# Kernel tuning notes

Hardware: AMD Instinct MI355X
Metric: run time of the kernel (lower is better)

## Reference

```python
"""Hybrid autoregressive decoder trunk with parallel head groups.

Each of DEPTH layers: h = RMSNorm(x); one combined input projection of h whose
columns are partitioned among three head groups (multi-head latent attention with
decoupled rotary key, differential attention with ALiBi, RWKV-7 time mixing) plus
a SiLU gate path of the full mixing width. Each group output is multiplied by its
slice of SiLU(gate); the groups are concatenated, mapped by one output projection
and added to the residual stream. A final RMSNorm closes the trunk.

Inputs:  x (BATCH, SEQ, D_MODEL) float32, positions (SEQ,) int32, per-layer
         weights stacked on a leading DEPTH axis (RWKV value-residual weights on a
         leading DEPTH-1 axis, used by layers 1..DEPTH-1).
Output:  (BATCH, SEQ, D_MODEL).
"""
import math
import jax, jax.numpy as jnp
from jax import lax
import numpy as np

D_MODEL = 1024
BATCH = 16
SEQ = 2048
DEPTH = 2

F32 = jnp.float32
D_MIX = D_MODEL
NORM_EPS = 1e-6
Q_BLOCK = 128
MLA_HEADS = 6
MLA_NOPE = 64
MLA_ROPE = 32
MLA_V = 64
MLA_Q_RANK = 256
MLA_KV_RANK = 128
ROPE_THETA = 10000.0
MLA_W = MLA_HEADS * MLA_V
DIFF_HEADS = 4
DIFF_DH = 32
DIFF_W = DIFF_HEADS * 2 * DIFF_DH
DIFF_SUBLN_EPS = 1e-5
RW_HEADS = 6
RW_N = 64
RW_W = RW_HEADS * RW_N
RW_DECAY_RANK = 64
RW_AAA_RANK = 64
RW_MV_RANK = 32
RW_GN_EPS = 64e-5
RW_SHIFT_BASE = 3 * RW_W + RW_DECAY_RANK + RW_AAA_RANK
C_BASE = MLA_Q_RANK + MLA_KV_RANK + MLA_ROPE + 3 * DIFF_W + D_MIX + RW_SHIFT_BASE


def _split(t, sizes):
    return jnp.split(t, np.cumsum(sizes).tolist(), axis=-1)


def _rmsnorm(x, g, eps=NORM_EPS):
    xf = x.astype(F32)
    y = xf * lax.rsqrt(jnp.mean(xf * xf, axis=-1, keepdims=True) + eps) * g.astype(F32)
    return y.astype(x.dtype)


def _rope(t, positions):
    half = t.shape[-1] // 2
    inv = ROPE_THETA ** (-jnp.arange(half, dtype=F32) / half)
    ang = positions.astype(F32)[:, None] * inv[None, :]
    cos = jnp.cos(ang)[None, :, None, :]
    sin = jnp.sin(ang)[None, :, None, :]
    t = t.astype(F32)
    t1, t2 = t[..., :half], t[..., half:]
    return jnp.concatenate([t1 * cos - t2 * sin, t1 * sin + t2 * cos], axis=-1)


def _causal_mask(q0, kend):
    q_idx = q0 + jnp.arange(Q_BLOCK)
    k_idx = jnp.arange(kend)
    return k_idx[None, :] <= q_idx[:, None]


def _alibi_slopes(n):
    return 2.0 ** (-8.0 * jnp.arange(1, n + 1, dtype=F32) / n)


def _mla_branch(cq, ckv, kpe, positions, g_q, g_kv, w_uq, w_ukv):
    B, S, _ = cq.shape
    dt = cq.dtype
    q = (_rmsnorm(cq, g_q) @ w_uq).reshape(B, S, MLA_HEADS, MLA_NOPE + MLA_ROPE)
    kv = (_rmsnorm(ckv, g_kv) @ w_ukv).reshape(B, S, MLA_HEADS, MLA_NOPE + MLA_V)
    q_nope, q_pe = q[..., :MLA_NOPE], q[..., MLA_NOPE:]
    k_nope, v = kv[..., :MLA_NOPE], kv[..., MLA_NOPE:]
    q_pe = _rope(q_pe, positions)
    k_pe = jnp.broadcast_to(_rope(kpe[:, :, None, :], positions), (B, S, MLA_HEADS, MLA_ROPE))
    q = jnp.concatenate([q_nope.astype(F32), q_pe], axis=-1).transpose(0, 2, 1, 3)
    k = jnp.concatenate([k_nope.astype(F32), k_pe], axis=-1).transpose(0, 2, 1, 3)
    v = v.astype(F32).transpose(0, 2, 1, 3)
    scale = (MLA_NOPE + MLA_ROPE) ** -0.5
    outs = []
    for q0 in range(0, S, Q_BLOCK):
        kend = q0 + Q_BLOCK
        s = jnp.einsum('bhqd,bhkd->bhqk', q[:, :, q0:kend], k[:, :, :kend]) * scale
        s = jnp.where(_causal_mask(q0, kend), s, -jnp.inf)
        p = jax.nn.softmax(s, axis=-1)
        outs.append(jnp.einsum('bhqk,bhkd->bhqd', p, v[:, :, :kend]))
    o = jnp.concatenate(outs, axis=2)
    return o.transpose(0, 2, 1, 3).reshape(B, S, MLA_W).astype(dt)


def _diff_branch(q, k, v, positions, lam, g_sub, layer):
    B, S, _ = q.shape
    dt = q.dtype
    q = q.astype(F32).reshape(B, S, DIFF_HEADS, 2, DIFF_DH).transpose(0, 2, 3, 1, 4)
    k = k.astype(F32).reshape(B, S, DIFF_HEADS, 2, DIFF_DH).transpose(0, 2, 3, 1, 4)
    v = v.astype(F32).reshape(B, S, DIFF_HEADS, 2 * DIFF_DH).transpose(0, 2, 1, 3)
    lam = lam.astype(F32)
    lam_init = 0.8 - 0.6 * math.exp(-0.3 * (layer + 1))
    lam_full = jnp.exp(jnp.sum(lam[0] * lam[1])) - jnp.exp(jnp.sum(lam[2] * lam[3])) + lam_init
    slopes = _alibi_slopes(DIFF_HEADS)[None, :, None, None, None]
    pos = positions.astype(F32)
    scale = DIFF_DH ** -0.5
    outs = []
    for q0 in range(0, S, Q_BLOCK):
        kend = q0 + Q_BLOCK
        s = jnp.einsum('bhmqd,bhmkd->bhmqk', q[:, :, :, q0:kend], k[:, :, :, :kend]) * scale
        dist = jnp.abs(pos[q0:kend, None] - pos[None, :kend])
        s = s - slopes * dist
        s = jnp.where(_causal_mask(q0, kend), s, -jnp.inf)
        p = jax.nn.softmax(s, axis=-1)
        a = p[:, :, 0] - lam_full * p[:, :, 1]
        outs.append(jnp.einsum('bhqk,bhkd->bhqd', a, v[:, :, :kend]))
    o = jnp.concatenate(outs, axis=2)
    o = _rmsnorm(o, g_sub, DIFF_SUBLN_EPS) * (1.0 - lam_init)
    return o.transpose(0, 2, 1, 3).reshape(B, S, DIFF_W).astype(dt)


def _wkv7_scan(r, w, k, v, a, b):
    B, S, H, N = r.shape

    def step(state, inp):
        r_t, w_t, k_t, v_t, a_t, b_t = inp
        sa = jnp.einsum('bhvk,bhk->bhv', state, a_t)
        state = (state * w_t[:, :, None, :] + sa[..., None] * b_t[:, :, None, :]
                 + v_t[..., None] * k_t[:, :, None, :])
        return state, jnp.einsum('bhvk,bhk->bhv', state, r_t)

    xs = tuple(jnp.moveaxis(t, 1, 0) for t in (r, w, k, v, a, b))
    _, ys = lax.scan(step, jnp.zeros((B, H, N, N), F32), xs)
    return jnp.moveaxis(ys, 0, 1)


def _rwkv7_branch(p, mu, w0, w2, a0, a2, k_k, k_a, r_k, ln_w, ln_b, v_first, v0, v2):
    B, S, _ = p.shape
    dt = p.dtype
    p = p.astype(F32)
    prev = jnp.pad(p, ((0, 0), (1, 0), (0, 0)))[:, :S]
    xs = p + (prev - p) * mu.astype(F32)
    r, k, v, hw, ha, hv = _split(xs, [RW_W, RW_W, RW_W, RW_DECAY_RANK, RW_AAA_RANK])
    w = -jax.nn.softplus(-(w0 + jnp.tanh(hw) @ w2)) - 0.5
    a = jax.nn.sigmoid(a0 + ha @ a2)
    if v_first is None:
        v_first = v
    else:
        v = v + (v_first - v) * jax.nn.sigmoid(v0 + hv @ v2)
    heads = lambda t: t.reshape(B, S, RW_HEADS, RW_N)
    kk = heads(k * k_k)
    kk = kk / jnp.maximum(jnp.sqrt(jnp.sum(kk * kk, axis=-1, keepdims=True)), 1e-12)
    k = k * (1.0 + (a - 1.0) * k_a)
    r, k, v, a = heads(r), heads(k), heads(v), heads(a)
    decay = jnp.exp(-jnp.exp(heads(w)))
    y = _wkv7_scan(r, decay, k, v, -kk, kk * a)
    mean = jnp.mean(y, axis=-1, keepdims=True)
    var = jnp.mean(jnp.square(y - mean), axis=-1, keepdims=True)
    y = ((y - mean) * lax.rsqrt(var + RW_GN_EPS) * ln_w.reshape(RW_HEADS, RW_N)
         + ln_b.reshape(RW_HEADS, RW_N))
    y = y + jnp.sum(r * k * r_k, axis=-1, keepdims=True) * v
    return y.reshape(B, S, RW_W).astype(dt), v_first


def setup_inputs(seed: int = 0) -> dict:
    key = jax.random.key(seed)
    ks = iter(jax.random.split(key, 32))
    normal = lambda shape, scale: jax.random.normal(next(ks), shape, F32) * scale
    gain = lambda shape: 1.0 + normal(shape, 0.02)
    uniform = lambda shape, lo, hi: jax.random.uniform(next(ks), shape, F32, lo, hi)
    L, Lv = DEPTH, DEPTH - 1
    x = normal((BATCH, SEQ, D_MODEL), 1.0)
    offset = jax.random.randint(next(ks), (), 0, 4096, dtype=jnp.int32)
    positions = offset + jnp.arange(SEQ, dtype=jnp.int32)
    return {
        'x': x,
        'positions': positions,
        'pre_g': gain((L, D_MODEL)),
        'w_in': normal((L, D_MODEL, C_BASE), D_MODEL ** -0.5),
        'w_in_vres': normal((Lv, D_MODEL, RW_MV_RANK), D_MODEL ** -0.5),
        'w_out': normal((L, D_MIX, D_MODEL), D_MIX ** -0.5),
        'mla_gq': gain((L, MLA_Q_RANK)),
        'mla_gkv': gain((L, MLA_KV_RANK)),
        'mla_wuq': normal((L, MLA_Q_RANK, MLA_HEADS * (MLA_NOPE + MLA_ROPE)), MLA_Q_RANK ** -0.5),
        'mla_wukv': normal((L, MLA_KV_RANK, MLA_HEADS * (MLA_NOPE + MLA_V)), MLA_KV_RANK ** -0.5),
        'diff_lam': normal((L, 4, DIFF_DH), 0.1),
        'diff_gsub': gain((L, 2 * DIFF_DH)),
        'rw_mu': uniform((L, RW_SHIFT_BASE), 0.0, 1.0),
        'rw_mu_vres': uniform((Lv, RW_MV_RANK), 0.0, 1.0),
        'rw_w0': uniform((L, RW_W), -6.0, -1.0),
        'rw_w2': normal((L, RW_DECAY_RANK, RW_W), RW_DECAY_RANK ** -0.5),
        'rw_a0': normal((L, RW_W), 0.1),
        'rw_a2': normal((L, RW_AAA_RANK, RW_W), RW_AAA_RANK ** -0.5),
        'rw_v0': 1.0 + normal((Lv, RW_W), 0.1),
        'rw_v2': normal((Lv, RW_MV_RANK, RW_W), RW_MV_RANK ** -0.5),
        'rw_kk': 0.85 + normal((L, RW_W), 0.02),
        'rw_ka': gain((L, RW_W)),
        'rw_rk': normal((L, RW_HEADS, RW_N), 0.1),
        'rw_lnw': gain((L, RW_W)),
        'rw_lnb': normal((L, RW_W), 0.02),
        'final_g': gain((D_MODEL,)),
    }


def reference(x, positions, pre_g, w_in, w_in_vres, w_out, mla_gq, mla_gkv, mla_wuq, mla_wukv,
              diff_lam, diff_gsub, rw_mu, rw_mu_vres, rw_w0, rw_w2, rw_a0, rw_a2, rw_v0, rw_v2,
              rw_kk, rw_ka, rw_rk, rw_lnw, rw_lnb, final_g):
    v_first = None
    for layer in range(DEPTH):
        h = _rmsnorm(x, pre_g[layer])
        if layer == 0:
            w_comb, mu = w_in[0], rw_mu[0]
            v0, v2 = None, None
        else:
            w_comb = jnp.concatenate([w_in[layer], w_in_vres[layer - 1]], axis=1)
            mu = jnp.concatenate([rw_mu[layer], rw_mu_vres[layer - 1]], axis=0)
            v0, v2 = rw_v0[layer - 1], rw_v2[layer - 1]
        proj = h @ w_comb
        cq, ckv, kpe, dq, dk, dv, gate, rw = _split(
            proj, [MLA_Q_RANK, MLA_KV_RANK, MLA_ROPE, DIFF_W, DIFF_W, DIFF_W, D_MIX])
        o_mla = _mla_branch(cq, ckv, kpe, positions, mla_gq[layer], mla_gkv[layer],
                            mla_wuq[layer], mla_wukv[layer])
        o_diff = _diff_branch(dq, dk, dv, positions, diff_lam[layer], diff_gsub[layer], layer)
        o_rw, v_first = _rwkv7_branch(rw, mu, rw_w0[layer], rw_w2[layer], rw_a0[layer], rw_a2[layer],
                                      rw_kk[layer], rw_ka[layer], rw_rk[layer], rw_lnw[layer],
                                      rw_lnb[layer], v_first, v0, v2)
        g_mla, g_diff, g_rw = _split(gate, [MLA_W, DIFF_W])
        mixed = jnp.concatenate([o_mla * jax.nn.silu(g_mla), o_diff * jax.nn.silu(g_diff),
                                 o_rw * jax.nn.silu(g_rw)], axis=-1)
        x = x + mixed @ w_out[layer]
    return _rmsnorm(x, final_g)
```

## Files before the change

### kernel.hip

```cpp
#include <hip/hip_runtime.h>
#include <hip/hip_cooperative_groups.h>
#include <cstdio>
#include <cstdint>
namespace cg = cooperative_groups;

#ifndef PROBE
#define PROBE 0
#endif
#ifndef MK_LAUNCHES
#define MK_LAUNCHES 1
#endif

typedef unsigned short bf16_t;
typedef short bf16x8 __attribute__((ext_vector_type(8)));
typedef float f32x4 __attribute__((ext_vector_type(4)));
#define DI __device__ __forceinline__

constexpr int NB = 16, SEQ = 2048, T = NB * SEQ, DM = 1024;
constexpr int NP = 3584;
constexpr int LDPA = 1536;
constexpr int LDPB = 1728;
constexpr int NPHASE = 9;
constexpr int NTH = 256;
constexpr int NSCAN = 192, NMLA = 96 * 16, NDIFF = 64 * 32, NATT = NMLA + NDIFF;
// ... 74 lines not shown
    for (int ni = 0; ni < 4; ++ni) acc[mi][ni] = (f32x4){0.f, 0.f, 0.f, 0.f};
  const int nk = K >> 6;
  for (int kt = 0; kt < nk; ++kt) {
    __syncthreads();
    *(uint4*)(sA + sr * 72 + skc * 8) = ra0; *(uint4*)(sA + (sr + 32) * 72 + skc * 8) = ra1;
    if (MI == 4) { *(uint4*)(sA + (sr + 64) * 72 + skc * 8) = ra2; *(uint4*)(sA + (sr + 96) * 72 + skc * 8) = ra3; }
    *(uint4*)(sB + sr * 72 + skc * 8) = rb0; *(uint4*)(sB + (sr + 32) * 72 + skc * 8) = rb1; *(uint4*)(sB + (sr + 64) * 72 + skc * 8) = rb2; *(uint4*)(sB + (sr + 96) * 72 + skc * 8) = rb3;
    __syncthreads();
    if (kt + 1 < nk) G_LOAD((kt + 1) * 64);
#pragma unroll
    for (int ks = 0; ks < 2; ++ks) {
      bf16x8 af[MI], bfr[4];
#pragma unroll
      for (int mi = 0; mi < MI; ++mi) af[mi] = *(const bf16x8*)(sA + (wm * 16 * MI + mi * 16 + lr) * 72 + ks * 32 + g * 8);
#pragma unroll
      for (int ni = 0; ni < 4; ++ni) bfr[ni] = *(const bf16x8*)(sB + (wn * 64 + ni * 16 + lr) * 72 + ks * 32 + g * 8);
#pragma unroll
      for (int mi = 0; mi < MI; ++mi)
#pragma unroll
        for (int ni = 0; ni < 4; ++ni) acc[mi][ni] = MFMA16(bfr[ni], af[mi], acc[mi][ni]);
    }
  }
#pragma unroll
  for (int mi = 0; mi < MI; ++mi)
#pragma unroll
    for (int ni = 0; ni < 4; ++ni) epi(row0 + wm * 16 * MI + mi * 16 + lr, col0 + wn * 64 + ni * 16 + 4 * g, acc[mi][ni]);
#undef G_LOAD
}

struct EpiRoute {
  bf16_t* pA; bf16_t* pB; bf16_t* VtD; int ncols;
  DI void operator()(int row, int col, f32x4 v) const {
    if (col >= ncols) return;
    if (col < 416) store4bf(pB + (size_t)row * LDPB + col, v);
    else if (col < 928) store4bf(pA + (size_t)row * LDPA + (col - 416), v);
    else if (col < 1184) {
      const int c = col - 928, h = c >> 6, dv = c & 63, b = row >> 11, s = row & 2047;
      bf16_t* q = VtD + ((size_t)((b * 4 + h) * 64 + dv)) * 2048 + s;
      q[0] = (bf16_t)f2bf(v[0]); q[2048] = (bf16_t)f2bf(v[1]); q[4096] = (bf16_t)f2bf(v[2]); q[6144] = (bf16_t)f2bf(v[3]);
    }
    else if (col < 2208) store4bf(pA + (size_t)row * LDPA + 512 + (col - 1184), v);
    else store4bf(pB + (size_t)row * LDPB + 416 + (col - 2208), v);
  }
};
struct EpiQ {
  bf16_t* Qm; const float* rs; int row0;
  DI void operator()(int row, int col, f32x4 v) const {
    if (col >= 576) return;
    const float r = rs[row - row0]; v = v * r;
    store4bf(Qm + (size_t)row * 576 + col, v);
  }
};
struct EpiKV {
  bf16_t* Km; bf16_t* VtM; const float* rs; int row0;
  DI void operator()(int row, int col, f32x4 v) const {
    const float r = rs[row - row0]; v = v * r;
    const int head = col >> 7, c = col & 127;
    if (c < 64) store4bf(Km + (size_t)row * 576 + head * 96 + c, v);
    else {
      const int b = row >> 11, s = row & 2047;
      bf16_t* q = VtM + ((size_t)((b * 6 + head) * 64 + (c - 64))) * 2048 + s;
      q[0] = (bf16_t)f2bf(v[0]); q[2048] = (bf16_t)f2bf(v[1]); q[4096] = (bf16_t)f2bf(v[2]); q[6144] = (bf16_t)f2bf(v[3]);
    }
  }
};
struct EpiW {
  bf16_t* wbuf; const float* w0;
  DI void operator()(int row, int col, f32x4 v) const {
    f32x4 o;
#pragma unroll
    for (int i = 0; i < 4; ++i) { const float val = v[i] + w0[col + i]; const float wv = -__logf(1.f + fexp(-val)) - 0.5f; o[i] = -fexp(wv); }
    store4bf(wbuf + (size_t)row * 384 + col, o);
  }
};
struct EpiA {
  bf16_t* abuf; bf16_t* kbuf; const float* a0; const float* ka;
  DI void operator()(int row, int col, f32x4 v) const {
    f32x4 kr = load4bf(kbuf + (size_t)row * 384 + col), a, kn;
#pragma unroll
    for (int i = 0; i < 4; ++i) { a[i] = sigm(v[i] + a0[col + i]); kn[i] = kr[i] * (1.f + (a[i] - 1.f) * ka[col + i]); }
    store4bf(abuf + (size_t)row * 384 + col, a);
    store4bf(kbuf + (size_t)row * 384 + col, kn);
  }
};
struct EpiV {
  bf16_t* vbuf; const bf16_t* pB; const float* v0; const float* mu;
  DI void operator()(int row, int col, f32x4 v) const {
    const int s = row & 2047;
    f32x4 p = load4bf(pB + (size_t)row * LDPB + 416 + 768 + col), pr = (f32x4){0.f, 0.f, 0.f, 0.f};
    if (s > 0) pr = load4bf(pB + (size_t)(row - 1) * LDPB + 416 + 768 + col);
    f32x4 vf = load4bf(vbuf + (size_t)row * 384 + col), o;
#pragma unroll
    for (int i = 0; i < 4; ++i) { const float xv = p[i] + (pr[i] - p[i]) * mu[768 + col + i]; const float sg = sigm(v[i] + v0[col + i]); o[i] = xv + (vf[i] - xv) * sg; }
    store4bf(vbuf + (size_t)row * 384 + col, o);
  }
};
struct EpiOut {
  const float* xin; float* xout;
  DI void operator()(int row, int col, f32x4 v) const {
    const f32x4 x = *(const f32x4*)(xin + (size_t)row * 1024 + col);
    *(f32x4*)(xout + (size_t)row * 1024 + col) = x + v;
  }
};

DI void convT(const float* __restrict__ src, int K, int N, bf16_t* dst, int Kpad, int NR, const float* scale, int gt, int ngt) {
  const int kcN = Kpad >> 3, total = NR * kcN;
  for (int idx = gt; idx < total; idx += ngt) {
    const int n = idx % NR, kc = idx / NR; uint4 o = {0u, 0u, 0u, 0u};
    if (n < N) {
      float v[8];
#pragma unroll
      for (int j = 0; j < 8; ++j) { const int k = kc * 8 + j; v[j] = (k < K) ? src[(size_t)k * N + n] * (scale ? scale[k] : 1.f) : 0.f; }
      o.x = pk2(v[0], v[1]); o.y = pk2(v[2], v[3]); o.z = pk2(v[4], v[5]); o.w = pk2(v[6], v[7]);
    }
    *(uint4*)(dst + (size_t)n * Kpad + kc * 8) = o;
  }
}
DI void norm_rows_bf16(const float* x, const float* gain, bf16_t* hb, int rbeg, int rend, int gw, int ngw, int lane) {
  for (int row = rbeg + gw; row < rend; row += ngw) {
    const f32x4* xr = (const f32x4*)(x + (size_t)row * 1024) + lane;
    f32x4 v[4]; float s = 0.f;
#pragma unroll
    for (int j = 0; j < 4; ++j) { v[j] = xr[64 * j]; s += v[j][0] * v[j][0] + v[j][1] * v[j][1] + v[j][2] * v[j][2] + v[j][3] * v[j][3]; }
    const float rstd = 1.f / sqrtf(wave_sum(s) * (1.f / 1024.f) + 1e-6f);
#pragma unroll
    for (int j = 0; j < 4; ++j) { const f32x4 gg = *((const f32x4*)gain + lane + 64 * j); store4bf(hb + (size_t)row * 1024 + 4 * lane + 256 * j, v[j] * rstd * gg); }
  }
}

DI void p2_unit(unsigned char* lds, const KP& p, int l, int rt) {
  unsigned char* ws = p.ws;
  const int tid = otid(), lane = tid & 63, w = tid >> 6, row0 = rt * 64;
  bf16_t* pB = (bf16_t*)(ws + OFF_R2);
  bf16_t* Qm = (bf16_t*)(ws + OFF_R1); bf16_t* Km = Qm + (size_t)T * 576;
  bf16_t* VtM = (bf16_t*)(ws + OFF_VTM);
  bf16_t* rbuf = (bf16_t*)(ws + OFF_SC); bf16_t* kbuf = rbuf + (size_t)T * 384; bf16_t* vbuf = kbuf + (size_t)T * 384;
  bf16_t* wbuf = vbuf + (size_t)T * 384; bf16_t* kkbuf = wbuf + (size_t)T * 384; bf16_t* abuf = kkbuf + (size_t)T * 384;
  bf16_t* LA = (bf16_t*)(ws + OFF_LA);
  const float* tab = (const float*)(ws + OFF_TAB);
  float* sRq = (float*)(lds + 36864); float* sRkv = sRq + 64;
  __syncthreads();
  {
    const int r = tid >> 2, part = tid & 3; const bf16_t* pr = pB + (size_t)(row0 + r) * LDPB;
    float sq = 0.f, sk = 0.f;
#pragma unroll
    for (int j = 0; j < 16; ++j) { f32x4 v = load4bf(pr + part * 64 + j * 4); sq += v[0] * v[0] + v[1] * v[1] + v[2] * v[2] + v[3] * v[3]; }
#pragma unroll
    for (int j = 0; j < 8; ++j) { f32x4 v = load4bf(pr + 256 + part * 32 + j * 4); sk += v[0] * v[0] + v[1] * v[1] + v[2] * v[2] + v[3] * v[3]; }
    sq += __shfl_xor(sq, 1); sq += __shfl_xor(sq, 2); sk += __shfl_xor(sk, 1); sk += __shfl_xor(sk, 2);
    if (part == 0) { sRq[r] = 1.f / sqrtf(sq * (1.f / 256.f) + 1e-6f); sRkv[r] = 1.f / sqrtf(sk * (1.f / 128.f) + 1e-6f); }
  }
  {
    const float* mu = p.in[12] + l * 1280; const float* kkw = p.in[20] + l * 384;
    for (int it = w; it < 64 * 6; it += 4) {
      const int t = it / 6, h = it - t * 6, row = row0 + t, s = row & 2047, col = h * 64 + lane;
      const bf16_t* pc = pB + (size_t)row * LDPB + 416 + col;
      float pr_ = bf2f(pc[0]), pk_ = bf2f(pc[384]), pv_ = bf2f(pc[768]), qr = 0.f, qk = 0.f, qv = 0.f;
      if (s > 0) { qr = bf2f(pc[-LDPB]); qk = bf2f(pc[384 - LDPB]); qv = bf2f(pc[768 - LDPB]); }
      const float xr = pr_ + (qr - pr_) * mu[col], xk = pk_ + (qk - pk_) * mu[384 + col], xv = pv_ + (qv - pv_) * mu[768 + col];
      const float kv_ = xk * kkw[col]; const float ss = wave_sum(kv_ * kv_);
      const float kk = kv_ / fmaxf(sqrtf(ss), 1e-12f);
      const size_t o = (size_t)row * 384 + col;
      rbuf[o] = (bf16_t)f2bf(xr); kbuf[o] = (bf16_t)f2bf(xk); kkbuf[o] = (bf16_t)f2bf(kk);
      if (l == 0) vbuf[o] = (bf16_t)f2bf(xv);
    }
    const float* muv = p.in[13];
    for (int idx = tid; idx < 64 * 192; idx += NTH) {
      const int t = idx / 192, j = idx - t * 192, row = row0 + t, s = row & 2047;
      float val = 0.f;
      if (j < 128 || (j < 160 && l > 0)) {
        const int sc_ = 1152 + j;
        const float m = (j < 128) ? mu[sc_] : muv[j - 128];
        const bf16_t* pc = pB + (size_t)row * LDPB + 416 + sc_;
        const float a = bf2f(pc[0]), b = (s > 0) ? bf2f(pc[-LDPB]) : 0.f;
        val = a + (b - a) * m;
        if (j < 64) val = 1.f - 2.f / (fexp(2.f * val) + 1.f);
      }
      LA[(size_t)row * 192 + j] = (bf16_t)f2bf(val);
    }
  }
  __syncthreads();
  {
    const bf16_t* WuqT = (const bf16_t*)(ws + OFF_WUQ + l * SZ_WUQ);
    const bf16_t* WukvT = (const bf16_t*)(ws + OFF_WUKV + l * SZ_WUKV);
    EpiQ eq{Qm, sRq, row0};
    for (int ct = 0; ct < 5; ++ct) gemm_tile<2>(lds, pB, LDPB, WuqT, 256, 256, row0, ct * 128, eq);
    EpiKV ek{Km, VtM, sRkv, row0};
    for (int ct = 0; ct < 6; ++ct) gemm_tile<2>(lds, pB + 256, LDPB, WukvT, 128, 128, row0, ct * 128, ek);
  }
  {
    const bf16_t* w2T = (const bf16_t*)(ws + OFF_W2 + l * SZ_L);
    const bf16_t* a2T = (const bf16_t*)(ws + OFF_A2 + l * SZ_L);
    const bf16_t* v2T = (const bf16_t*)(ws + OFF_V2);
    EpiW ew{wbuf, p.in[14] + l * 384};
    for (int ct = 0; ct < 3; ++ct) gemm_tile<2>(lds, LA, 192, w2T, 64, 64, row0, ct * 128, ew);
    EpiA ea{abuf, kbuf, p.in[16] + l * 384, p.in[21] + l * 384};
    for (int ct = 0; ct < 3; ++ct) gemm_tile<2>(lds, LA + 64, 192, a2T, 64, 64, row0, ct * 128, ea);
    if (l > 0) {
      EpiV ev{vbuf, pB, p.in[18], p.in[12] + l * 1280};
      for (int ct = 0; ct < 3; ++ct) gemm_tile<2>(lds, LA + 128, 192, v2T, 64, 64, row0, ct * 128, ev);
    }
  }
  __syncthreads();
  {
    for (int idx = tid; idx < 64 * 16; idx += NTH) {
      const int r = idx >> 4, i = idx & 15, row = row0 + r, s = row & 2047;
      const float c = tab[s * 32 + i], sn = tab[s * 32 + 16 + i];
      bf16_t* q = Qm + (size_t)row * 576 + 64;
#pragma unroll
      for (int h = 0; h < 6; ++h) { const float t1 = bf2f(q[h * 96 + i]), t2 = bf2f(q[h * 96 + 16 + i]); q[h * 96 + i] = (bf16_t)f2bf(t1 * c - t2 * sn); q[h * 96 + 16 + i] = (bf16_t)f2bf(t1 * sn + t2 * c); }
      const float k1 = bf2f(pB[(size_t)row * LDPB + 384 + i]), k2 = bf2f(pB[(size_t)row * LDPB + 400 + i]);
      const bf16_t o1 = (bf16_t)f2bf(k1 * c - k2 * sn), o2 = (bf16_t)f2bf(k1 * sn + k2 * c);
      bf16_t* kq = Km + (size_t)row * 576 + 64;
#pragma unroll
      for (int h = 0; h < 6; ++h) { kq[h * 96 + i] = o1; kq[h * 96 + 16 + i] = o2; }
    }
  }
}

DI void scan_unit(unsigned char* lds, const KP& p, int unit) {
  unsigned char* ws = p.ws;
  float* sm = (float*)lds;
  const int tid = otid(), lane = tid & 63, w16 = tid >> 6, rg = lane >> 4, cg_ = lane & 15;
  const int hid = unit >> 1, half = unit & 1, b = hid / 6, h = hid - b * 6;
  const bf16_t* rbuf = (const bf16_t*)(ws + OFF_SC); const bf16_t* kbuf = rbuf + (size_t)T * 384; const bf16_t* vbuf = kbuf + (size_t)T * 384;
  const bf16_t* wbuf = vbuf + (size_t)T * 384; const bf16_t* kkbuf = wbuf + (size_t)T * 384; const bf16_t* abuf = kkbuf + (size_t)T * 384;
  bf16_t* ybuf = (bf16_t*)(ws + OFF_R2);
  const int st = tid >> 4, sp = tid & 15;
  const size_t gbase = ((size_t)b * 2048) * 384 + h * 64 + sp * 4;
  uint2 qw, qk, qkk, qa, qr, qv;
#define SCAN_LOAD(t0) do { const size_t o_ = gbase + (size_t)((t0) + st) * 384; qw = *(const uint2*)(wbuf + o_); qk = *(const uint2*)(kbuf + o_); qkk = *(const uint2*)(kkbuf + o_); \
    qa = *(const uint2*)(abuf + o_); qr = *(const uint2*)(rbuf + o_); qv = *(const uint2*)(vbuf + o_); } while (0)
  f32x4 S0 = (f32x4){0.f, 0.f, 0.f, 0.f}, S1 = (f32x4){0.f, 0.f, 0.f, 0.f};
  SCAN_LOAD(0);
  const int rowoff = half * 32 + w16 * 8 + rg * 2;
  bf16_t* yout = ybuf + ((size_t)b * 2048) * 384 + h * 64 + rowoff;
  __builtin_amdgcn_s_setprio(3);
  for (int ch = 0; ch < 128; ++ch) {
    __syncthreads();
    {
      float* d = sm + st * 400 + sp * 4;
      const f32x4 fw = up4(qw), fk = up4(qk), fkk = up4(qkk), fa = up4(qa), fr = up4(qr), fv = up4(qv);
      f32x4 dec;
#pragma unroll
      for (int i = 0; i < 4; ++i) dec[i] = fexp(fw[i]);
      const f32x4 bp = fkk * fa;
      float be = bp[0] * fr[0] + bp[1] * fr[1] + bp[2] * fr[2] + bp[3] * fr[3];
      float ka = fk[0] * fr[0] + fk[1] * fr[1] + fk[2] * fr[2] + fk[3] * fr[3];
      be = rowsum16(be); ka = rowsum16(ka);
      *(f32x4*)(d) = dec; *(f32x4*)(d + 64) = fk; *(f32x4*)(d + 128) = -fkk; *(f32x4*)(d + 192) = bp; *(f32x4*)(d + 256) = dec * fr; *(f32x4*)(d + 320) = fv;
      if (sp == 0) { sm[st * 400 + 384] = be; sm[st * 400 + 385] = ka; }
    }
    __syncthreads();
    if (ch + 1 < 128) SCAN_LOAD((ch + 1) * 16);
#pragma unroll 4
    for (int t = 0; t < 16; ++t) {
      const float* q = sm + t * 400;
      const f32x4 w4 = *(const f32x4*)(q + 4 * cg_), k4 = *(const f32x4*)(q + 64 + 4 * cg_), a4 = *(const f32x4*)(q + 128 + 4 * cg_);
      const f32x4 b4 = *(const f32x4*)(q + 192 + 4 * cg_), r4 = *(const f32x4*)(q + 256 + 4 * cg_);
      const float v0 = q[320 + rowoff], v1 = q[321 + rowoff], be = q[384], ka = q[385];
      float sa0 = S0[0] * a4[0] + S0[1] * a4[1] + S0[2] * a4[2] + S0[3] * a4[3];
      float sa1 = S1[0] * a4[0] + S1[1] * a4[1] + S1[2] * a4[2] + S1[3] * a4[3];
      float y0 = S0[0] * r4[0] + S0[1] * r4[1] + S0[2] * r4[2] + S0[3] * r4[3];
      float y1 = S1[0] * r4[0] + S1[1] * r4[1] + S1[2] * r4[2] + S1[3] * r4[3];
      sa0 = rowsum16(sa0); sa1 = rowsum16(sa1); y0 = rowsum16(y0); y1 = rowsum16(y1);
      S0 = S0 * w4 + (b4 * sa0 + k4 * v0);
      S1 = S1 * w4 + (b4 * sa1 + k4 * v1);
      y0 += sa0 * be + v0 * ka; y1 += sa1 * be + v1 * ka;
      if (cg_ == 0) *(unsigned*)(yout + (size_t)(ch * 16 + t) * 384) = pk2(y0, y1);
    }
  }
  __builtin_amdgcn_s_setprio(0);
#undef SCAN_LOAD
}

template <bool DIFF>
DI void attn_unit(unsigned char* lds, const bf16_t* __restrict__ Qb, const bf16_t* __restrict__ Kb, int ld, const bf16_t* __restrict__ Vt,
                  const bf16_t* __restrict__ gate, bf16_t* mixed, const int* __restrict__ pos, int qb, int h, int rowb,
                  float lam_full, float lam_init, const float* __restrict__ gsub) {
  constexpr int KS = DIFF ? 1 : 3, NM = DIFF ? 2 : 1, KW = DIFF ? 72 : 104, NQT = DIFF ? 1 : 2, QU = 64 * NQT;
  bf16_t* sK = (bf16_t*)lds; bf16_t* sV = sK + 64 * KW;
  const int tid = otid(), lane = tid & 63, w = tid >> 6, lr = lane & 15, g = lane >> 4;
  const int q0 = qb * QU, qw0 = q0 + 16 * NQT * w;
  bf16x8 qf[NM][NQT][KS];
#pragma unroll
  for (int m = 0; m < NM; ++m)
#pragma unroll
    for (int qt = 0; qt < NQT; ++qt)
#pragma unroll
      for (int ks = 0; ks < KS; ++ks) qf[m][qt][ks] = *(const bf16x8*)(Qb + (size_t)(qw0 + 16 * qt + lr) * ld + m * 32 + ks * 32 + g * 8);
  f32x4 O[NM][4][NQT]; float mrun[NM][NQT], lrun[NM][NQT];
#pragma unroll
  for (int m = 0; m < NM; ++m)
#pragma unroll
    for (int qt = 0; qt < NQT; ++qt) { mrun[m][qt] = -INFINITY; lrun[m][qt] = 0.f;
#pragma unroll
      for (int dt = 0; dt < 4; ++dt) O[m][dt][qt] = (f32x4){0.f, 0.f, 0.f, 0.f}; }
  float posq[2] = {0.f, 0.f};
  if (DIFF) { posq[0] = (float)pos[qw0 + lr]; if (NQT > 1) posq[1] = (float)pos[qw0 + 16 + lr]; }
  const float sc = DIFF ? (0.17677669529663687f * 1.4426950408889634f) : (0.10206207261596575f * 1.4426950408889634f);
  const float slope2 = DIFF ? ex2(-2.f * (float)(h + 1)) * 1.4426950408889634f : 0.f;
  const int nkt = (q0 + QU) / 64;
  const int vr = tid >> 3, vc = tid & 7;
  int kr0, kc0, kr1, kc1, kr2 = 0, kc2 = 0;
  if (DIFF) { kr0 = vr; kc0 = vc; kr1 = vr + 32; kc1 = vc; }
  else { kr0 = tid / 12; kc0 = tid - kr0 * 12; kr1 = (tid + 256) / 12; kc1 = (tid + 256) - kr1 * 12; kr2 = (tid + 512) / 12; kc2 = (tid + 512) - kr2 * 12; }
  uint4 rk0, rk1, rk2 = {0u, 0u, 0u, 0u}, rv0, rv1;
#define ATT_LOAD(j_) do { rk0 = *(const uint4*)(Kb + (size_t)(64 * (j_) + kr0) * ld + kc0 * 8); rk1 = *(const uint4*)(Kb + (size_t)(64 * (j_) + kr1) * ld + kc1 * 8); \
    if (!DIFF) rk2 = *(const uint4*)(Kb + (size_t)(64 * (j_) + kr2) * ld + kc2 * 8); \
    rv0 = *(const uint4*)(Vt + (size_t)vr * 2048 + 64 * (j_) + vc * 8); rv1 = *(const uint4*)(Vt + (size_t)(vr + 32) * 2048 + 64 * (j_) + vc * 8); } while (0)
  ATT_LOAD(0);
  for (int j = 0; j < nkt; ++j) {
    __syncthreads();
    *(uint4*)(sK + kr0 * KW + kc0 * 8) = rk0; *(uint4*)(sK + kr1 * KW + kc1 * 8) = rk1; if (!DIFF) *(uint4*)(sK + kr2 * KW + kc2 * 8) = rk2;
    *(uint4*)(sV + vr * 72 + vc * 8) = rv0; *(uint4*)(sV + (vr + 32) * 72 + vc * 8) = rv1;
    __syncthreads();
    if (j + 1 < nkt) ATT_LOAD(j + 1);
    if (64 * j <= qw0 + 16 * NQT - 1) {
      const bool domask = (64 * j + 63 > qw0);
      int4 pk[4];
      if (DIFF) {
#pragma unroll
        for (int kt = 0; kt < 4; ++kt) pk[kt] = *(const int4*)(pos + 64 * j + 16 * kt + 4 * g);
      }
#pragma unroll
      for (int m = 0; m < NM; ++m) {
        f32x4 s[4][NQT];
#pragma unroll
        for (int kt = 0; kt < 4; ++kt) {
#pragma unroll
          for (int qt = 0; qt < NQT; ++qt) s[kt][qt] = (f32x4){0.f, 0.f, 0.f, 0.f};
#pragma unroll
          for (int ks = 0; ks < KS; ++ks) {
            const bf16x8 kf = *(const bf16x8*)(sK + (16 * kt + lr) * KW + m * 32 + ks * 32 + g * 8);
#pragma unroll
            for (int qt = 0; qt < NQT; ++qt) s[kt][qt] = MFMA16(kf, qf[m][qt][ks], s[kt][qt]);
          }
        }
#pragma unroll
        for (int kt = 0; kt < 4; ++kt)
#pragma unroll
          for (int qt = 0; qt < NQT; ++qt)
#pragma unroll
            for (int i = 0; i < 4; ++i) {
              float v = s[kt][qt][i] * sc;
              if (DIFF) { const int pki = (i == 0) ? pk[kt].x : (i == 1) ? pk[kt].y : (i == 2) ? pk[kt].z : pk[kt].w; v -= slope2 * fabsf(posq[qt] - (float)pki); }
              if (domask && (64 * j + 16 * kt + 4 * g + i > qw0 + 16 * qt + lr)) v = -INFINITY;
              s[kt][qt][i] = v;
            }
#pragma unroll
        for (int qt = 0; qt < NQT; ++qt) {
          float mx = -INFINITY;
#pragma unroll
          for (int kt = 0; kt < 4; ++kt)
#pragma unroll
            for (int i = 0; i < 4; ++i) mx = fmaxf(mx, s[kt][qt][i]);
          mx = fmaxf(mx, __shfl_xor(mx, 16)); mx = fmaxf(mx, __shfl_xor(mx, 32));
          const float mn = fmaxf(mrun[m][qt], mx), alpha = ex2(mrun[m][qt] - mn); mrun[m][qt] = mn;
          float ls = 0.f;
#pragma unroll
          for (int kt = 0; kt < 4; ++kt)
#pragma unroll
            for (int i = 0; i < 4; ++i) { const float pv = ex2(s[kt][qt][i] - mn); ls += pv; s[kt][qt][i] = pv; }
          lrun[m][qt] = lrun[m][qt] * alpha + ls;
#pragma unroll
          for (int dt = 0; dt < 4; ++dt) O[m][dt][qt] = O[m][dt][qt] * alpha;
        }
#pragma unroll
        for (int s2 = 0; s2 < 2; ++s2) {
          bf16x8 pf[NQT];
#pragma unroll
          for (int qt = 0; qt < NQT; ++qt) {
            uint4 u; u.x = pk2(s[2 * s2][qt][0], s[2 * s2][qt][1]); u.y = pk2(s[2 * s2][qt][2], s[2 * s2][qt][3]);
            u.z = pk2(s[2 * s2 + 1][qt][0], s[2 * s2 + 1][qt][1]); u.w = pk2(s[2 * s2 + 1][qt][2], s[2 * s2 + 1][qt][3]);
            pf[qt] = __builtin_bit_cast(bf16x8, u);
          }
#pragma unroll
          for (int dt = 0; dt < 4; ++dt) {
            const uint2 lo = *(const uint2*)(sV + (16 * dt + lr) * 72 + 32 * s2 + 4 * g), hi = *(const uint2*)(sV + (16 * dt + lr) * 72 + 32 * s2 + 16 + 4 * g);
            uint4 u; u.x = lo.x; u.y = lo.y; u.z = hi.x; u.w = hi.y;
            const bf16x8 vf = __builtin_bit_cast(bf16x8, u);
#pragma unroll
            for (int qt = 0; qt < NQT; ++qt) O[m][dt][qt] = MFMA16(vf, pf[qt], O[m][dt][qt]);
          }
        }
      }
    }
  }
#undef ATT_LOAD
#pragma unroll
  for (int qt = 0; qt < NQT; ++qt) {
    const size_t row = (size_t)rowb + qw0 + 16 * qt + lr;
    float inv[NM];
#pragma unroll
    for (int m = 0; m < NM; ++m) { float lt = lrun[m][qt]; lt += __shfl_xor(lt, 16); lt += __shfl_xor(lt, 32); inv[m] = 1.f / lt; }
    if (!DIFF) {
#pragma unroll
      for (int dt = 0; dt < 4; ++dt) {
        const int col = h * 64 + 16 * dt + 4 * g;
        const f32x4 gt = load4bf(gate + row * LDPA + 512 + col); f32x4 o = O[0][dt][qt] * inv[0];
#pragma unroll
        for (int i = 0; i < 4; ++i) o[i] *= silu(gt[i]);
        store4bf(mixed + row * 1024 + col, o);
      }
    } else {
      f32x4 o[4]; float ss = 0.f;
#pragma unroll
      for (int dt = 0; dt < 4; ++dt) { o[dt] = O[0][dt][qt] * inv[0] - O[NM - 1][dt][qt] * (lam_full * inv[NM - 1]); ss += o[dt][0] * o[dt][0] + o[dt][1] * o[dt][1] + o[dt][2] * o[dt][2] + o[dt][3] * o[dt][3]; }
      ss += __shfl_xor(ss, 16); ss += __shfl_xor(ss, 32);
      const float rs = (1.f / sqrtf(ss * (1.f / 64.f) + 1e-5f)) * (1.f - lam_init);
#pragma unroll
      for (int dt = 0; dt < 4; ++dt) {
        const int dvc = 16 * dt + 4 * g, col = h * 64 + dvc;
        const f32x4 gs = *(const f32x4*)(gsub + dvc); const f32x4 gt = load4bf(gate + row * LDPA + 512 + 384 + col);
        f32x4 r;
#pragma unroll
        for (int i = 0; i < 4; ++i) r[i] = o[dt][i] * rs * gs[i] * silu(gt[i]);
        store4bf(mixed + row * 1024 + 384 + col, r);
      }
    }
  }
}

DI void p4_unit(unsigned char* lds, const KP& p, int l, int rt) {
  unsigned char* ws = p.ws;
  const int tid = otid(), lane = tid & 63, w = tid >> 6, row0 = rt * 64;
  const bf16_t* rbuf = (const bf16_t*)(ws + OFF_SC); const bf16_t* kbuf = rbuf + (size_t)T * 384; const bf16_t* vbuf = kbuf + (size_t)T * 384;
  const bf16_t* ybuf = (const bf16_t*)(ws + OFF_R2); bf16_t* mixed = (bf16_t*)(ws + OFF_R2 + SZ_SC);
  const bf16_t* pA = (const bf16_t*)(ws + OFF_PA);
  const float* lnw = p.in[23] + l * 384; const float* lnb = p.in[24] + l * 384; const float* rk = p.in[22] + l * 384;
  for (int it = w; it < 64 * 6; it += 4) {
    const int t = it / 6, h = it - t * 6, row = row0 + t, col = h * 64 + lane; const size_t o = (size_t)row * 384 + col;
    const float y = bf2f(ybuf[o]), r = bf2f(rbuf[o]), k = bf2f(kbuf[o]), v = bf2f(vbuf[o]);
    const float mean = wave_sum(y) * (1.f / 64.f); const float d = y - mean; const float var = wave_sum(d * d) * (1.f / 64.f);
    const float dot = wave_sum(r * k * rk[col]);
    float outv = d * (1.f / sqrtf(var + 64e-5f)) * lnw[col] + lnb[col] + dot * v;
    const float gt = bf2f(pA[(size_t)row * LDPA + 512 + 640 + col]);
    mixed[(size_t)row * 1024 + 640 + col] = (bf16_t)f2bf(outv * silu(gt));
  }
  __syncthreads();
  const bf16_t* WoT = (const bf16_t*)(ws + OFF_WO + l * SZ_WO);
  EpiOut eo{l == 0 ? p.in[0] : p.out, p.out};
  for (int ct = 0; ct < 8; ++ct) gemm_tile<2>(lds, mixed, 1024, WoT, 1024, 1024, row0, ct * 128, eo);
  __syncthreads();
  if (l == 0) norm_rows_bf16(p.out, p.in[2] + 1024, (bf16_t*)(ws + OFF_R1), row0, row0 + 64, w, 4, lane);
  else {
    const float* fg = p.in[25];
    for (int row = row0 + w; row < row0 + 64; row += 4) {
      f32x4* xr = (f32x4*)(p.out + (size_t)row * 1024) + lane;
      f32x4 v[4]; float s = 0.f;
#pragma unroll
      for (int j = 0; j < 4; ++j) { v[j] = xr[64 * j]; s += v[j][0] * v[j][0] + v[j][1] * v[j][1] + v[j][2] * v[j][2] + v[j][3] * v[j][3]; }
      const float rstd = 1.f / sqrtf(wave_sum(s) * (1.f / 1024.f) + 1e-6f);
#pragma unroll
      for (int j = 0; j < 4; ++j) { const f32x4 gg = *((const f32x4*)fg + lane + 64 * j); xr[64 * j] = v[j] * rstd * gg; }
    }
  }
}

DI void p3_run(unsigned char* lds, int* s_unit, const KP& p, int l) {
  unsigned char* ws = p.ws;
  const int tid = otid();
  unsigned* ctrS = (unsigned*)(ws + OFF_CTL) + 16 * (2 * l + 1);
  unsigned* ctrA = (unsigned*)(ws + OFF_CTL) + 16 * (2 * l + 2);
  unsigned* cucnt = (unsigned*)(ws + OFF_CU) + 4096 * l;
  const bf16_t* pA = (const bf16_t*)(ws + OFF_PA);
  const bf16_t* Qm = (const bf16_t*)(ws + OFF_R1); const bf16_t* Km = Qm + (size_t)T * 576;
  bf16_t* mixed = (bf16_t*)(ws + OFF_R2 + SZ_SC);
  const int* pos = (const int*)p.in[1];
  const float* lam = p.in[10] + l * 128;
  float d0 = 0.f, d1 = 0.f;
  for (int i = 0; i < 32; ++i) { d0 += lam[i] * lam[32 + i]; d1 += lam[64 + i] * lam[96 + i]; }
  const float lam_init = 0.8f - 0.6f * expf(-0.3f * (float)(l + 1));
  const float lam_full = expf(d0) - expf(d1) + lam_init;
  bool prefer_scan = false, sdone = false;
  if (tid == 0) {
    const unsigned xcc = (unsigned)__builtin_amdgcn_s_getreg((3 << 11) | 20) & 0xFu;
    const unsigned cu = (unsigned)__builtin_amdgcn_s_getreg((7 << 11) | (8 << 6) | 4) & 0xFFu;
    prefer_scan = (atomicAdd(cucnt + ((xcc << 8) | cu), 1u) == 0u);
  }
  for (;;) {
    __syncthreads();
    if (tid == 0) {
      int code = -1;
      if (prefer_scan && !sdone) { const unsigned u = atomicAdd(ctrS, 1u); if (u < (unsigned)NSCAN) code = (int)u; else sdone = true; }
      if (code < 0) { const unsigned u = atomicAdd(ctrA, 1u); if (u < (unsigned)NATT) code = NSCAN + (int)u; }
      if (code < 0 && !sdone) { const unsigned u = atomicAdd(ctrS, 1u); if (u < (unsigned)NSCAN) code = (int)u; else sdone = true; }
      *s_unit = code;
    }
    __syncthreads();
    const int u = *s_unit;
    if (u < 0) break;
    if (u < NSCAN) scan_unit(lds, p, u);
    else if (u < NSCAN + NMLA) {
      const int v = u - NSCAN, qb = 15 - v / 96, bh = v % 96, b = bh / 6, h = bh - b * 6;
      attn_unit<false>(lds, Qm + (size_t)b * 2048 * 576 + h * 96, Km + (size_t)b * 2048 * 576 + h * 96, 576, (const bf16_t*)(ws + OFF_VTM) + (size_t)bh * 64 * 2048,
                       pA, mixed, pos, qb, h, b * 2048, 0.f, 0.f, nullptr);
    } else {
      const int v = u - NSCAN - NMLA, qb = 31 - v / 64, bh = v % 64, b = bh >> 2, h = bh & 3;
      attn_unit<true>(lds, pA + (size_t)b * 2048 * LDPA + h * 64, pA + (size_t)b * 2048 * LDPA + 256 + h * 64, LDPA, (const bf16_t*)(ws + OFF_VTD) + (size_t)bh * 64 * 2048,
                      pA, mixed, pos, qb, h, b * 2048, lam_full, lam_init, p.in[11] + l * 64);
    }
  }
}

__global__ void __launch_bounds__(NTH, 2) mk_fwd(KP p) {
  __shared__ __attribute__((aligned(16))) unsigned char lds[36864 + 1024];
  __shared__ int s_unit;
  cg::grid_group grid = cg::this_grid();
  unsigned char* ws = p.ws;
  const int tid = otid(), lane = tid & 63, w = tid >> 6;
  const int G = gridDim.x, bid = blockIdx.x;
#define RUN(k) (p.ph_lo <= (k) && (k) < p.ph_hi)
#define SEAM(k) do { if (RUN(k) && RUN((k) + 1)) grid.sync(); } while (0)

  if (RUN(0)) {
    const int gt = bid * NTH + tid, ngt = G * NTH;
    if (gt < 128) ((unsigned*)(ws + OFF_CTL))[gt] = 0u;
    for (int i = gt; i < 2 * 4096; i += ngt) ((unsigned*)(ws + OFF_CU))[i] = 0u;
    for (int l = 0; l < 2; ++l) {
      bf16_t* Wc = (bf16_t*)(ws + OFF_WC + l * SZ_WC);
      if (l == 0) convT(p.in[3], 1024, 3488, Wc, 1024, NP, nullptr, gt, ngt);
      else { convT(p.in[3] + (size_t)1024 * 3488, 1024, 3488, Wc, 1024, 3488, nullptr, gt, ngt); convT(p.in[4], 1024, 32, Wc + (size_t)3488 * 1024, 1024, 96, nullptr, gt, ngt); }
      convT(p.in[5] + (size_t)l * 1024 * 1024, 1024, 1024, (bf16_t*)(ws + OFF_WO + l * SZ_WO), 1024, 1024, nullptr, gt, ngt);
      convT(p.in[8] + (size_t)l * 256 * 576, 256, 576, (bf16_t*)(ws + OFF_WUQ + l * SZ_WUQ), 256, 640, p.in[6] + l * 256, gt, ngt);
      convT(p.in[9] + (size_t)l * 128 * 768, 128, 768, (bf16_t*)(ws + OFF_WUKV + l * SZ_WUKV), 128, 768, p.in[7] + l * 128, gt, ngt);
      convT(p.in[15] + (size_t)l * 64 * 384, 64, 384, (bf16_t*)(ws + OFF_W2 + l * SZ_L), 64, 384, nullptr, gt, ngt);
      convT(p.in[17] + (size_t)l * 64 * 384, 64, 384, (bf16_t*)(ws + OFF_A2 + l * SZ_L), 64, 384, nullptr, gt, ngt);
    }
    convT(p.in[19], 32, 384, (bf16_t*)(ws + OFF_V2), 64, 384, nullptr, gt, ngt);
    {
      float* tab = (float*)(ws + OFF_TAB); const int* pos = (const int*)p.in[1];
      for (int idx = gt; idx < 2048 * 16; idx += ngt) {
        const int s = idx >> 4, i = idx & 15;
        const float inv = exp2f(-(float)i * (13.287712379549449f / 16.f));
        const float ang = (float)pos[s] * inv;
        double rev = (double)ang * 0.15915494309189535; rev -= __builtin_rint(rev);
        tab[s * 32 + i] = __builtin_amdgcn_cosf((float)rev); tab[s * 32 + 16 + i] = __builtin_amdgcn_sinf((float)rev);
      }
    }
    norm_rows_bf16(p.in[0], p.in[2], (bf16_t*)(ws + OFF_R1), 0, T, bid * 4 + w, G * 4, lane);
  }
  SEAM(0);
  for (int l = 0; l < 2; ++l) {
    const int pb = 1 + 4 * l;
    if (RUN(pb)) {
      EpiRoute e{(bf16_t*)(ws + OFF_PA), (bf16_t*)(ws + OFF_R2), (bf16_t*)(ws + OFF_VTD), l ? 3520 : 3488};
      const bf16_t* hb = (const bf16_t*)(ws + OFF_R1); const bf16_t* Wc = (const bf16_t*)(ws + OFF_WC + l * SZ_WC);
      for (int rep = 0; rep < ((PROBE == 1 && l == 0) ? 2 : 1); ++rep)
      for (int u = bid; u < 256 * 28; u += G) { const int rt = u / 28, ct = u - rt * 28; gemm_tile<4>(lds, hb, 1024, Wc, 1024, 1024, rt * 128, ct * 128, e); }
    }
    SEAM(pb);
    if (RUN(pb + 1)) { for (int rep = 0; rep < ((PROBE == 2 && l == 0) ? 2 : 1); ++rep) { if (rep) grid.sync(); for (int rt = bid; rt < 512; rt += G) p2_unit(lds, p, l, rt); } }
    SEAM(pb + 1);
    if (RUN(pb + 2)) {
      p3_run(lds, &s_unit, p, l);
#if PROBE == 3
      if (l == 0) { grid.sync(); for (int u = bid; u < NSCAN; u += G) { __syncthreads(); scan_unit(lds, p, u); } }
#endif
    }
    SEAM(pb + 2);
    if (RUN(pb + 3)) { for (int rep = 0; rep < ((PROBE == 5 && l == 0) ? 2 : 1); ++rep) { if (rep) grid.sync(); for (int rt = bid; rt < 512; rt += G) p4_unit(lds, p, l, rt); } }
    SEAM(pb + 3);
  }
#undef RUN
#undef SEAM
}

extern "C" void kernel_launch(void* const* d_in, const int* in_sizes, int n_in, void* d_out, int out_size, void* d_ws, size_t ws_size, hipStream_t stream) {
  static int grid = 0;
  if (grid == 0) {
    if (n_in != 26 || ws_size < WS_END) { fprintf(stderr, "kernel_launch: need 26 inputs and %zu bytes of workspace (got %d, %zu)\n", (size_t)WS_END, n_in, ws_size); grid = -1; return; }
    int dev = 0, cus = 0, per_cu = 0;
    (void)hipGetDevice(&dev);
    (void)hipDeviceGetAttribute(&cus, hipDeviceAttributeMultiprocessorCount, dev);
    (void)hipOccupancyMaxActiveBlocksPerMultiprocessor(&per_cu, (const void*)mk_fwd, NTH, 0);
    if (per_cu > 2) per_cu = 2;
    if (per_cu < 1) { fprintf(stderr, "kernel_launch: occupancy query returned %d\n", per_cu); per_cu = 1; }
    grid = cus * per_cu;
  }
  if (grid < 0) return;
  KP p{};
  for (int i = 0; i < 26; ++i) p.in[i] = (const float*)d_in[i];
  p.out = (float*)d_out; p.ws = (unsigned char*)d_ws;
  if (MK_LAUNCHES == 1) {
    p.ph_lo = 0; p.ph_hi = NPHASE;
    void* args[] = {&p};
    hipError_t e = hipLaunchCooperativeKernel((const void*)mk_fwd, dim3(grid), dim3(NTH), args, 0, stream);
    if (e != hipSuccess) fprintf(stderr, "cooperative launch failed: %s (grid %d)\n", hipGetErrorString(e), grid);
  } else {
    for (int k = 0; k < NPHASE; ++k) { p.ph_lo = k; p.ph_hi = k + 1; hipLaunchKernelGGL(mk_fwd, dim3(grid), dim3(NTH), 0, stream, p); }
  }
}
```

Baseline: 3.993 ms.

## Replace cooperative grid syncs with custom atomic barrier and restructure RWKV elementwise loops

Replaces grid.sync at every phase seam except the first with a hand-written sense-counter barrier built on agent-scope atomics in workspace, zeroed by a host memset before each launch. The RWKV token-shift and group-norm loops are restructured so each wave handles a whole row, with per-lane weights hoisted into registers and six heads' loads batched before the wave reductions. The LoRA-input shift loop gives each of 192 threads one column and processes eight rows at a time. The aims are lower barrier latency and better memory-level parallelism, at the cost of an extra memset launch and correctness risk in the custom barrier.

```diff
diff --git a/kernel.hip b/kernel.hip
--- a/kernel.hip
+++ b/kernel.hip
@@ -250,31 +250,47 @@
   }
   {
     const float* mu = p.in[12] + l * 1280; const float* kkw = p.in[20] + l * 384;
-    for (int it = w; it < 64 * 6; it += 4) {
-      const int t = it / 6, h = it - t * 6, row = row0 + t, s = row & 2047, col = h * 64 + lane;
-      const bf16_t* pc = pB + (size_t)row * LDPB + 416 + col;
-      float pr_ = bf2f(pc[0]), pk_ = bf2f(pc[384]), pv_ = bf2f(pc[768]), qr = 0.f, qk = 0.f, qv = 0.f;
-      if (s > 0) { qr = bf2f(pc[-LDPB]); qk = bf2f(pc[384 - LDPB]); qv = bf2f(pc[768 - LDPB]); }
-      const float xr = pr_ + (qr - pr_) * mu[col], xk = pk_ + (qk - pk_) * mu[384 + col], xv = pv_ + (qv - pv_) * mu[768 + col];
-      const float kv_ = xk * kkw[col]; const float ss = wave_sum(kv_ * kv_);
-      const float kk = kv_ / fmaxf(sqrtf(ss), 1e-12f);
-      const size_t o = (size_t)row * 384 + col;
-      rbuf[o] = (bf16_t)f2bf(xr); kbuf[o] = (bf16_t)f2bf(xk); kkbuf[o] = (bf16_t)f2bf(kk);
-      if (l == 0) vbuf[o] = (bf16_t)f2bf(xv);
+    float mur[6], muk[6], muv_[6], kkw_[6];
+#pragma unroll
+    for (int h = 0; h < 6; ++h) { mur[h] = mu[h * 64 + lane]; muk[h] = mu[384 + h * 64 + lane]; muv_[h] = mu[768 + h * 64 + lane]; kkw_[h] = kkw[h * 64 + lane]; }
+    for (int t = w; t < 64; t += 4) {
+      const int row = row0 + t, s = row & 2047;
+      const bf16_t* pc = pB + (size_t)row * LDPB + 416 + lane;
+      const bf16_t* pp = (s > 0) ? pc - LDPB : pc;
+      const float pm = (s > 0) ? 1.f : 0.f;
+      float cr[6], ck[6], cv[6], qr[6], qk[6], qv[6];
+#pragma unroll
+      for (int h = 0; h < 6; ++h) { cr[h] = bf2f(pc[h * 64]); ck[h] = bf2f(pc[384 + h * 64]); cv[h] = bf2f(pc[768 + h * 64]); qr[h] = bf2f(pp[h * 64]) * pm; qk[h] = bf2f(pp[384 + h * 64]) * pm; qv[h] = bf2f(pp[768 + h * 64]) * pm; }
+#pragma unroll
+      for (int h = 0; h < 6; ++h) {
+        const float xr = cr[h] + (qr[h] - cr[h]) * mur[h], xk = ck[h] + (qk[h] - ck[h]) * muk[h], xv = cv[h] + (qv[h] - cv[h]) * muv_[h];
+        const float kv_ = xk * kkw_[h]; const float ss = wave_sum(kv_ * kv_);
+        const float kk = kv_ / fmaxf(sqrtf(ss), 1e-12f);
+        const size_t o = (size_t)row * 384 + h * 64 + lane;
+        rbuf[o] = (bf16_t)f2bf(xr); kbuf[o] = (bf16_t)f2bf(xk); kkbuf[o] = (bf16_t)f2bf(kk);
+        if (l == 0) vbuf[o] = (bf16_t)f2bf(xv);
+      }
     }
     const float* muv = p.in[13];
-    for (int idx = tid; idx < 64 * 192; idx += NTH) {
-      const int t = idx / 192, j = idx - t * 192, row = row0 + t, s = row & 2047;
-      float val = 0.f;
-      if (j < 128 || (j < 160 && l > 0)) {
-        const int sc_ = 1152 + j;
-        const float m = (j < 128) ? mu[sc_] : muv[j - 128];
-        const bf16_t* pc = pB + (size_t)row * LDPB + 416 + sc_;
-        const float a = bf2f(pc[0]), b = (s > 0) ? bf2f(pc[-LDPB]) : 0.f;
-        val = a + (b - a) * m;
-        if (j < 64) val = 1.f - 2.f / (fexp(2.f * val) + 1.f);
+    if (tid < 192) {
+      const int j = tid; const bool act = (j < 128) || (j < 160 && l > 0);
+      const int sc_ = 1152 + j;
+      const float m = (j < 128) ? mu[sc_] : (j < 160 ? muv[j - 128] : 0.f);
+      for (int tb = 0; tb < 64; tb += 8) {
+        float a[8], bq[8];
+#pragma unroll
+        for (int u = 0; u < 8; ++u) {
+          const int row = row0 + tb + u, s = row & 2047;
+          const bf16_t* pc = pB + (size_t)row * LDPB + 416 + sc_;
+          a[u] = act ? bf2f(pc[0]) : 0.f; bq[u] = (act && s > 0) ? bf2f(pc[-LDPB]) : 0.f;
+        }
+#pragma unroll
+        for (int u = 0; u < 8; ++u) {
+          float val = a[u] + (bq[u] - a[u]) * m;
+          if (j < 64) val = 1.f - 2.f / (fexp(2.f * val) + 1.f);
+          LA[(size_t)(row0 + tb + u) * 192 + j] = (bf16_t)f2bf(val);
+        }
       }
-      LA[(size_t)row * 192 + j] = (bf16_t)f2bf(val);
     }
   }
   __syncthreads();
@@ -527,14 +543,23 @@
   const bf16_t* ybuf = (const bf16_t*)(ws + OFF_R2); bf16_t* mixed = (bf16_t*)(ws + OFF_R2 + SZ_SC);
   const bf16_t* pA = (const bf16_t*)(ws + OFF_PA);
   const float* lnw = p.in[23] + l * 384; const float* lnb = p.in[24] + l * 384; const float* rk = p.in[22] + l * 384;
-  for (int it = w; it < 64 * 6; it += 4) {
-    const int t = it / 6, h = it - t * 6, row = row0 + t, col = h * 64 + lane; const size_t o = (size_t)row * 384 + col;
-    const float y = bf2f(ybuf[o]), r = bf2f(rbuf[o]), k = bf2f(kbuf[o]), v = bf2f(vbuf[o]);
-    const float mean = wave_sum(y) * (1.f / 64.f); const float d = y - mean; const float var = wave_sum(d * d) * (1.f / 64.f);
-    const float dot = wave_sum(r * k * rk[col]);
-    float outv = d * (1.f / sqrtf(var + 64e-5f)) * lnw[col] + lnb[col] + dot * v;
-    const float gt = bf2f(pA[(size_t)row * LDPA + 512 + 640 + col]);
-    mixed[(size_t)row * 1024 + 640 + col] = (bf16_t)f2bf(outv * silu(gt));
+  {
+    float lw[6], lb[6], rkk[6];
+#pragma unroll
+    for (int h = 0; h < 6; ++h) { lw[h] = lnw[h * 64 + lane]; lb[h] = lnb[h * 64 + lane]; rkk[h] = rk[h * 64 + lane]; }
+    for (int t = w; t < 64; t += 4) {
+      const int row = row0 + t; const size_t o = (size_t)row * 384 + lane;
+      float y[6], r[6], k[6], v[6], gt[6];
+#pragma unroll
+      for (int h = 0; h < 6; ++h) { y[h] = bf2f(ybuf[o + h * 64]); r[h] = bf2f(rbuf[o + h * 64]); k[h] = bf2f(kbuf[o + h * 64]); v[h] = bf2f(vbuf[o + h * 64]); gt[h] = bf2f(pA[(size_t)row * LDPA + 512 + 640 + h * 64 + lane]); }
+#pragma unroll
+      for (int h = 0; h < 6; ++h) {
+        const float mean = wave_sum(y[h]) * (1.f / 64.f); const float d = y[h] - mean; const float var = wave_sum(d * d) * (1.f / 64.f);
+        const float dot = wave_sum(r[h] * k[h] * rkk[h]);
+        const float outv = d * (1.f / sqrtf(var + 64e-5f)) * lw[h] + lb[h] + dot * v[h];
+        mixed[(size_t)row * 1024 + 640 + h * 64 + lane] = (bf16_t)f2bf(outv * silu(gt[h]));
+      }
+    }
   }
   __syncthreads();
   const bf16_t* WoT = (const bf16_t*)(ws + OFF_WO + l * SZ_WO);
@@ -602,6 +627,27 @@
   }
 }
 
+DI void gbar(unsigned* bw, unsigned nblk) {
+  asm volatile("s_waitcnt vmcnt(0)" ::: "memory");
+  __syncthreads();
+  if (threadIdx.x == 0) {
+    __builtin_amdgcn_fence(__ATOMIC_RELEASE, "agent");
+    asm volatile("s_waitcnt vmcnt(0)" ::: "memory");
+    const unsigned g = __hip_atomic_load(bw + 64, __ATOMIC_RELAXED, __HIP_MEMORY_SCOPE_AGENT);
+    const unsigned prev = __hip_atomic_fetch_add(bw, 1u, __ATOMIC_RELAXED, __HIP_MEMORY_SCOPE_AGENT);
+    if (prev == nblk - 1u) {
+      __hip_atomic_store(bw, 0u, __ATOMIC_RELAXED, __HIP_MEMORY_SCOPE_AGENT);
+      __builtin_amdgcn_fence(__ATOMIC_RELEASE, "agent");
+      __hip_atomic_fetch_add(bw + 64, 1u, __ATOMIC_RELAXED, __HIP_MEMORY_SCOPE_AGENT);
+    } else {
+      while (__hip_atomic_load(bw + 64, __ATOMIC_RELAXED, __HIP_MEMORY_SCOPE_AGENT) == g) __builtin_amdgcn_s_sleep(1);
+    }
+    __builtin_amdgcn_fence(__ATOMIC_ACQUIRE, "agent");
+    asm volatile("s_waitcnt vmcnt(0)" ::: "memory");
+  }
+  __syncthreads();
+}
+
 __global__ void __launch_bounds__(NTH, 2) mk_fwd(KP p) {
   __shared__ __attribute__((aligned(16))) unsigned char lds[36864 + 1024];
   __shared__ int s_unit;
@@ -610,11 +656,10 @@
   const int tid = otid(), lane = tid & 63, w = tid >> 6;
   const int G = gridDim.x, bid = blockIdx.x;
 #define RUN(k) (p.ph_lo <= (k) && (k) < p.ph_hi)
-#define SEAM(k) do { if (RUN(k) && RUN((k) + 1)) grid.sync(); } while (0)
+#define SEAM(k) do { if (RUN(k) && RUN((k) + 1)) { if ((k) == 0) grid.sync(); else gbar((unsigned*)(ws + OFF_CTL) + 512, (unsigned)G); } } while (0)
 
   if (RUN(0)) {
     const int gt = bid * NTH + tid, ngt = G * NTH;
-    if (gt < 128) ((unsigned*)(ws + OFF_CTL))[gt] = 0u;
     for (int i = gt; i < 2 * 4096; i += ngt) ((unsigned*)(ws + OFF_CU))[i] = 0u;
     for (int l = 0; l < 2; ++l) {
       bf16_t* Wc = (bf16_t*)(ws + OFF_WC + l * SZ_WC);
@@ -640,6 +685,12 @@
     norm_rows_bf16(p.in[0], p.in[2], (bf16_t*)(ws + OFF_R1), 0, T, bid * 4 + w, G * 4, lane);
   }
   SEAM(0);
+#if PROBE == 8
+  for (int i = 0; i < 10; ++i) grid.sync();
+#endif
+#if PROBE == 6
+  if (RUN(0)) { norm_rows_bf16(p.in[0], p.in[2], (bf16_t*)(ws + OFF_R1), 0, T, bid * 4 + w, G * 4, lane); grid.sync(); }
+#endif
   for (int l = 0; l < 2; ++l) {
     const int pb = 1 + 4 * l;
     if (RUN(pb)) {
@@ -678,6 +729,7 @@
     grid = cus * per_cu;
   }
   if (grid < 0) return;
+  (void)hipMemsetAsync(d_ws, 0, 4096, stream);
   KP p{};
   for (int i = 0; i < 26; ++i) p.in[i] = (const float*)d_in[i];
   p.out = (float*)d_out; p.ws = (unsigned char*)d_ws;
```

Result: faster. 3.778 ms (-5.4%).
